# Optimization experiments

Hardware: AMD Instinct MI355X
Metric: run time of the kernel (lower is better)

The kernel has to match this reference:

```python
import jax, jax.numpy as jnp
from jax import lax
import numpy as np

D_MODEL = 1024
BATCH = 2
SEQ = 8192
DEPTH = 2

CTX_LEN = 256
GRID_W = 64
EPS = 1e-6

GLA_HEADS = 4
GLA_DK = 32
GLA_DV = 64
GLA_QK = GLA_HEADS * GLA_DK
W_GLA = GLA_HEADS * GLA_DV
GLA_RANK = 16
GLA_TAU = 16.0
GLA_CHUNK = 64
GLA_GATE_BIAS = 2.0
FFT_GROUPS = 4
FFT_DG = 64
W_FFT = FFT_GROUPS * FFT_DG
W_CONV = 256
CONV_WIDTH = 3
POOL_WINDOWS = (2, 4, 8, 16)
POOL_GROUPS = 4
POOL_DG = 64
W_POOL = POOL_GROUPS * POOL_DG
D_MIX = W_GLA + W_FFT + W_CONV + W_POOL
D_FF = 2816

COL_SIZES = (GLA_QK, W_GLA, GLA_RANK, GLA_RANK, GLA_QK, W_GLA, W_FFT, W_CONV, W_CONV, W_CONV, W_POOL)
D_IN = sum(COL_SIZES)
SPLITS = tuple(int(s) for s in np.cumsum(COL_SIZES)[:-1])
KVA_COLS = GLA_QK + W_GLA + 2 * GLA_RANK


def rmsnorm(x, g):
    xf = x.astype(jnp.float32)
    y = xf * lax.rsqrt(jnp.mean(xf * xf, axis=-1, keepdims=True) + EPS)
    return (y * g.astype(jnp.float32)).astype(x.dtype)


def on_grid(fn, u, grid):
    if not grid:
        return fn(u)
    b, n, ch = u.shape
    rows = n // GRID_W
    return fn(u.reshape(b, rows, GRID_W, ch)).reshape(b, n, ch)


def dwconv3(u, w, bias):
    pad = [(0, 0)] * (u.ndim - 2) + [(1, 1), (0, 0)]
    up = jnp.pad(u, pad)
    return up[..., :-2, :] * w[0] + up[..., 1:-1, :] * w[1] + up[..., 2:, :] * w[2] + bias


def pool_minus_self(u, window):
    n = u.shape[-2]
    t = np.arange(n)
    lo = np.clip(t - window // 2, 0, n - 1)
    hi = np.clip(t + window // 2 - 1, 0, n - 1)
    count = jnp.asarray((hi - lo + 1).astype(np.float32)[:, None])
    uf = u.astype(jnp.float32)
    cs = jnp.cumsum(uf, axis=-2)
    cs = jnp.concatenate([jnp.zeros_like(cs[..., :1, :]), cs], axis=-2)
    total = jnp.take(cs, hi + 1, axis=-2) - jnp.take(cs, lo, axis=-2)
    return (total / count - uf).astype(u.dtype)


def pool_mixer(u, w_pool, scale, grid):
    def f(z):
        return jnp.concatenate(
            [pool_minus_self(z[..., i * POOL_DG:(i + 1) * POOL_DG], w) for i, w in enumerate(POOL_WINDOWS)],
            axis=-1)
    p = on_grid(f, u, grid)
    b, n, _ = u.shape
    y = jnp.einsum('bngc,gcd->bngd', p.reshape(b, n, POOL_GROUPS, POOL_DG), w_pool)
    return y.reshape(b, n, W_POOL) * scale


def fourier_mixer(u, w_f):
    b, n, _ = u.shape
    uf = u.astype(jnp.float32).reshape(b, n, FFT_GROUPS, FFT_DG)
    f = jnp.fft.fft2(uf, axes=(1, 3), norm='ortho').real.astype(u.dtype)
    y = jnp.einsum('bngc,gcd->bngd', f, w_f)
    return y.reshape(b, n, W_FFT)


def gla_kv_decay(p_k, p_v, p_af, p_ab, w_a2, b_a2):
    b, n, _ = p_k.shape
    k = p_k.astype(jnp.float32).reshape(b, n, GLA_HEADS, GLA_DK)
    v = p_v.astype(jnp.float32).reshape(b, n, GLA_HEADS, GLA_DV)
    la_f = jax.nn.log_sigmoid((p_af @ w_a2[0] + b_a2[0]).astype(jnp.float32)) / GLA_TAU
    la_b = jax.nn.log_sigmoid((p_ab @ w_a2[1] + b_a2[1]).astype(jnp.float32)) / GLA_TAU
    return (k, v, la_f.reshape(b, n, GLA_HEADS, GLA_DK), la_b.reshape(b, n, GLA_HEADS, GLA_DK))


def gla_chunked(q, k, v, log_a, h0):
    b, n, h, dk = q.shape
    dv = v.shape[-1]
    nc = n // GLA_CHUNK
    causal = np.tril(np.ones((GLA_CHUNK, GLA_CHUNK), dtype=bool))[None, :, :, None, None]

    def to_chunks(t):
        return t.reshape(b, nc, GLA_CHUNK, h, t.shape[-1]).swapaxes(0, 1)

    def step(state, inp):
        qc, kc, vc, ac = inp
        cum = jnp.cumsum(ac, axis=1)
        o_inter = jnp.einsum('bihk,bhkv->bihv', qc * jnp.exp(cum), state)
        diff = cum[:, :, None] - cum[:, None, :]
        decay = jnp.where(causal, jnp.exp(jnp.minimum(diff, 0.0)), 0.0)
        attn = jnp.einsum('bihk,bjhk,bijhk->bhij', qc, kc, decay)
        o_intra = jnp.einsum('bhij,bjhv->bihv', attn, vc)
        last = cum[:, -1]
        k_dec = kc * jnp.exp(last[:, None] - cum)
        new_state = state * jnp.exp(last)[..., None] + jnp.einsum('bjhk,bjhv->bhkv', k_dec, vc)
        return new_state, o_intra + o_inter

    state, o = lax.scan(step, h0, (to_chunks(q), to_chunks(k), to_chunks(v), to_chunks(log_a)))
    return o.swapaxes(0, 1).reshape(b, n, h, dv), state


def gla_final_state(k, v, log_a):
    cum = jnp.cumsum(log_a, axis=1)
    return jnp.einsum('blhk,blhv->bhkv', k * jnp.exp(cum[:, -1:] - cum), v)


def mixers(p, grid, h0_f, h0_b, w_a2, b_a2, gla_g, fft_w, conv_w, conv_b, pool_w, pool_scale):
    p_k, p_v, p_af, p_ab, p_q, p_g, p_fft, p_h, p_bg, p_cg, p_pool = jnp.split(p, SPLITS, axis=-1)
    b, n, _ = p.shape
    k, v, la_f, la_b = gla_kv_decay(p_k, p_v, p_af, p_ab, w_a2, b_a2)
    q = p_q.astype(jnp.float32).reshape(b, n, GLA_HEADS, GLA_DK) * (GLA_DK ** -0.5)
    o_f, s_f = gla_chunked(q, k, v, la_f, h0_f)
    o_b, s_b = gla_chunked(jnp.flip(q, 1), jnp.flip(k, 1), jnp.flip(v, 1), jnp.flip(la_b, 1), h0_b)
    o = rmsnorm(o_f + jnp.flip(o_b, 1), gla_g)
    o = o * jax.nn.silu(p_g.astype(jnp.float32).reshape(b, n, GLA_HEADS, GLA_DV))
    y_gla = o.reshape(b, n, W_GLA).astype(p.dtype)
    y_fft = fourier_mixer(p_fft, fft_w)
    y_conv = p_bg * on_grid(lambda z: dwconv3(z, conv_w, conv_b), p_cg * p_h, grid)
    y_pool = pool_mixer(p_pool, pool_w, pool_scale, grid)
    return jnp.concatenate([y_gla, y_fft, y_conv, y_pool], axis=-1), (s_f, s_b)


def conv_ffn(h, grid, w_up, cw, cb, w_down):
    a, u = jnp.split(h @ w_up, 2, axis=-1)
    a = on_grid(lambda z: dwconv3(z, cw, cb), a, grid)
    return (jax.nn.silu(a) * u) @ w_down


def setup_inputs(seed: int = 0) -> dict:
    key = jax.random.key(seed)
    ks = jax.random.split(key, 23)
    D = D_MODEL

    def nrm(k, shape, scale):
        return jax.random.normal(k, shape, jnp.float32) * scale

    return {
        'x': nrm(ks[0], (BATCH, SEQ, D), 1.0),
        'c': nrm(ks[1], (BATCH, D), 1.0),
        'ctx': nrm(ks[2], (BATCH, CTX_LEN, D), 1.0),
        'c_ctx': nrm(ks[3], (D,), 1.0),
        'norm1_g': 1.0 + nrm(ks[4], (DEPTH, D), 0.02),
        'norm2_g': 1.0 + nrm(ks[5], (DEPTH, D), 0.02),
        'w_mod': nrm(ks[6], (DEPTH, D, 6 * D), 0.5 * D ** -0.5),
        'b_mod': nrm(ks[7], (DEPTH, 6 * D), 0.02),
        'w_in': nrm(ks[8], (DEPTH, D, D_IN), D ** -0.5),
        'gla_w_a2': nrm(ks[9], (DEPTH, 2, GLA_RANK, GLA_QK), GLA_RANK ** -0.5),
        'gla_b_a2': GLA_GATE_BIAS + nrm(ks[10], (DEPTH, 2, GLA_QK), 0.1),
        'gla_norm_g': 1.0 + nrm(ks[11], (DEPTH, GLA_DV), 0.02),
        'fft_w': nrm(ks[12], (DEPTH, FFT_GROUPS, FFT_DG, FFT_DG), FFT_DG ** -0.5),
        'conv_w': nrm(ks[13], (DEPTH, CONV_WIDTH, W_CONV), CONV_WIDTH ** -0.5),
        'conv_b': nrm(ks[14], (DEPTH, W_CONV), 0.02),
        'pool_w': nrm(ks[15], (DEPTH, POOL_GROUPS, POOL_DG, POOL_DG), POOL_DG ** -0.5),
        'pool_scale': 1.0 + nrm(ks[16], (DEPTH, W_POOL), 0.1),
        'w_out': nrm(ks[17], (DEPTH, D_MIX, D), D_MIX ** -0.5),
        'ffn_w_up': nrm(ks[18], (DEPTH, D, 2 * D_FF), D ** -0.5),
        'ffn_conv_w': nrm(ks[19], (DEPTH, CONV_WIDTH, D_FF), CONV_WIDTH ** -0.5),
        'ffn_conv_b': nrm(ks[20], (DEPTH, D_FF), 0.02),
        'ffn_w_down': nrm(ks[21], (DEPTH, D_FF, D), D_FF ** -0.5),
        'final_norm_g': 1.0 + nrm(ks[22], (D,), 0.02),
    }


def reference(x, c, ctx, c_ctx, norm1_g, norm2_g, w_mod, b_mod, w_in, gla_w_a2, gla_b_a2, gla_norm_g,
              fft_w, conv_w, conv_b, pool_w, pool_scale, w_out, ffn_w_up, ffn_conv_w, ffn_conv_b,
              ffn_w_down, final_norm_g):
    D = D_MODEL
    s_lat = jax.nn.silu(c)
    s_ctx = jax.nn.silu(c_ctx)
    xc = ctx
    for i in range(DEPTH):
        last = i == DEPTH - 1
        if last:
            mod_c = s_ctx @ w_mod[i][:, :2 * D] + b_mod[i][:2 * D]
            csh1, csc1 = jnp.split(mod_c, 2)
            hc = rmsnorm(xc, norm1_g[i]) * (1 + csc1) + csh1
            pc = hc @ w_in[i][:, :KVA_COLS]
            pk, pv, paf, pab = jnp.split(pc, SPLITS[:3], axis=-1)
            k_c, v_c, la_f_c, la_b_c = gla_kv_decay(pk, pv, paf, pab, gla_w_a2[i], gla_b_a2[i])
            h_f = gla_final_state(k_c, v_c, la_f_c)
            h_b = gla_final_state(jnp.flip(k_c, 1), jnp.flip(v_c, 1), jnp.flip(la_b_c, 1))
        else:
            mod_c = s_ctx @ w_mod[i] + b_mod[i]
            csh1, csc1, cg1, csh2, csc2, cg2 = jnp.split(mod_c, 6)
            hc = rmsnorm(xc, norm1_g[i]) * (1 + csc1) + csh1
            zeros = jnp.zeros((xc.shape[0], GLA_HEADS, GLA_DK, GLA_DV), jnp.float32)
            yc, (h_f, h_b) = mixers(hc @ w_in[i], False, zeros, zeros, gla_w_a2[i], gla_b_a2[i],
                                    gla_norm_g[i], fft_w[i], conv_w[i], conv_b[i], pool_w[i], pool_scale[i])
            xc = xc + cg1 * (yc @ w_out[i])
            hc2 = rmsnorm(xc, norm2_g[i]) * (1 + csc2) + csh2
            xc = xc + cg2 * conv_ffn(hc2, False, ffn_w_up[i], ffn_conv_w[i], ffn_conv_b[i], ffn_w_down[i])
        mod = s_lat @ w_mod[i] + b_mod[i]
        sh1, sc1, g1, sh2, sc2, g2 = [m[:, None, :] for m in jnp.split(mod, 6, axis=-1)]
        hx = rmsnorm(x, norm1_g[i]) * (1 + sc1) + sh1
        yx, _ = mixers(hx @ w_in[i], True, h_f, h_b, gla_w_a2[i], gla_b_a2[i], gla_norm_g[i],
                       fft_w[i], conv_w[i], conv_b[i], pool_w[i], pool_scale[i])
        x = x + g1 * (yx @ w_out[i])
        hx2 = rmsnorm(x, norm2_g[i]) * (1 + sc2) + sh2
        x = x + g2 * conv_ffn(hx2, True, ffn_w_up[i], ffn_conv_w[i], ffn_conv_b[i], ffn_w_down[i])
    return rmsnorm(x, final_norm_g)
```

## Files before the change

kernel.hip:

```cpp
#include <hip/hip_runtime.h>
#include <hip/hip_cooperative_groups.h>
#include <cstdio>
#include <cstdint>
namespace cg = cooperative_groups;
namespace pg8 {
#define PG8_LAS __attribute__((address_space(3)))
typedef unsigned short bf16_t;
typedef short bf16x8 __attribute__((ext_vector_type(8)));
typedef float f32x4 __attribute__((ext_vector_type(4)));
typedef unsigned u32x4 __attribute__((ext_vector_type(4)));
constexpr int BM = 256, BK = 64, HALF = 128, HTB = HALF * BK * 2  , STAGE_BYTES = 8 * HTB, NXCD = 8, WGM = 8;

__host__ __device__ __forceinline__ int lds_byte(int r, int c) { const int st = (r >> 4) * 2 + (c >> 5), rr = r & 15, cc = c & 31, ob = rr * 64 + cc * 2; return st * 1024 + (ob ^ (((ob >> 9) & 1) << 5)); }
__host__ __device__ __forceinline__ void stage_rc(int b, int& R, int& C) { const int st = b / 1024, sb = b % 1024, swz = sb ^ (((sb >> 9) & 1) << 5); R = (st >> 1) * 16 + swz / 64; C = (st & 1) * 32 + (swz % 64) / 2; }
__host__ __device__ __forceinline__ int perm32(int rho) { const int n = rho >> 4, i = rho & 15; return 8 * (i >> 2) + 4 * n + (i & 3); }

struct Unit { int pm, pn, ks; };
struct Gemm { const bf16_t* A; const bf16_t* Bt; int M, N, K, ld; };

struct StaticOrder {
    int nM, nN, nwg, G, c;
    __host__ __device__ void init(int M, int N, int G_, int c_) { nM = M / BM; nN = N / BM; nwg = nM * nN; G = G_; c = c_; }
    __host__ __device__ bool next(int i, Unit& u) const {
        const long L = (long)i * G + c; if (L >= nwg) return false;
// ... 162 lines not shown
constexpr size_t WS_END = 255 * MiB;
static_assert(WS_W + 2 * W_LAYER_B <= WS_HX, "weights");
static_assert(WS_P + (size_t)MT * DFF * 2 <= WS_XC, "act");
constexpr int RING_BYTES = 131072, LDS_BYTES = 147456;

struct Params {
    const float *x, *c, *ctx, *c_ctx, *norm1_g, *norm2_g, *w_mod, *b_mod, *w_in, *w_a2, *b_a2, *gla_g, *fft_w, *conv_w, *conv_b, *pool_w,
        *pool_scale, *w_out, *w_up, *ffn_cw, *ffn_cb, *w_down, *final_g;
    float* out; unsigned char* ws;
};

typedef const __attribute__((address_space(4))) Params* PP;
__device__ __forceinline__ unsigned f2bf(float f) { unsigned u = __builtin_bit_cast(unsigned, f); return (u + 0x7fffu + ((u >> 16) & 1u)) >> 16; }
__device__ __forceinline__ unsigned pk2(float lo, float hi) { return f2bf(lo) | (f2bf(hi) << 16); }
__device__ __forceinline__ float bf2f(unsigned h) { return __builtin_bit_cast(float, h << 16); }
__device__ __forceinline__ float bflo(unsigned w) { return __builtin_bit_cast(float, w << 16); }
__device__ __forceinline__ float bfhi(unsigned w) { return __builtin_bit_cast(float, w & 0xffff0000u); }
__device__ __forceinline__ float shfl_f(float v, int src_lane) { return __builtin_bit_cast(float, __builtin_amdgcn_ds_bpermute(src_lane << 2, __builtin_bit_cast(int, v))); }
__device__ __forceinline__ float wave_sum(float v, int lane) {
#pragma unroll
    for (int o = 1; o < 64; o <<= 1) v += shfl_f(v, lane ^ o);
    return v;
}
__device__ __forceinline__ float silu_f(float x) { return x * __builtin_amdgcn_rcpf(1.f + __expf(-x)); }
__device__ __forceinline__ float cos_rev(float r) { return __builtin_amdgcn_cosf(r); }
__device__ __forceinline__ float sin_rev(float r) { return __builtin_amdgcn_sinf(r); }
__device__ __forceinline__ bf16x8 pack8(float a0, float a1, float a2, float a3, float a4, float a5, float a6, float a7) {
    u32x4 w; w.x = pk2(a0, a1); w.y = pk2(a2, a3); w.z = pk2(a4, a5); w.w = pk2(a6, a7); return __builtin_bit_cast(bf16x8, w);
}
#define MFMA16(a, b, c) __builtin_amdgcn_mfma_f32_16x16x32_bf16(a, b, c, 0, 0, 0)

struct EpiP {
    static constexpr bool PERM = true, AFTER_DRAIN = false;
    bf16* O; const float* ba2;
    __device__ __forceinline__ void operator()(const pg8::f32x4 (&acc)[2][2][4][2], const pg8::Unit& u, int wr, int wc, int fr, int fq) const {
        const int row0 = u.pm * 256 + wr * 64 + fr, col0 = u.pn * 256 + wc * 32 + 8 * fq;
        const bool la = (u.pn == 2);
#pragma unroll
        for (int ai = 0; ai < 2; ++ai)
#pragma unroll
            for (int m = 0; m < 4; ++m) { bf16* rowp = O + (size_t)(row0 + ai * 128 + m * 16) * NP + col0;
#pragma unroll
                for (int bj = 0; bj < 2; ++bj) { pg8::f32x4 v0 = acc[ai][bj][m][0], v1 = acc[ai][bj][m][1];
                    if (la) { const float* bp = ba2 + (col0 + bj * 128 - PLA); const f32x4 b0 = *(const f32x4*)bp, b1 = *(const f32x4*)(bp + 4);
#pragma unroll
                        for (int e = 0; e < 4; ++e) { float xa = v0[e] + b0[e], xb = v1[e] + b1[e];
                            v0[e] = (fminf(xa, 0.f) - __logf(1.f + __expf(-fabsf(xa)))) * 0.0625f; v1[e] = (fminf(xb, 0.f) - __logf(1.f + __expf(-fabsf(xb)))) * 0.0625f; } }
                    u32x4 w; w.x = pg8::cvt_pk_bf16(v0[0], v0[1]); w.y = pg8::cvt_pk_bf16(v0[2], v0[3]); w.z = pg8::cvt_pk_bf16(v1[0], v1[1]); w.w = pg8::cvt_pk_bf16(v1[2], v1[3]);
                    *(u32x4*)(rowp + bj * 128) = w; } }
    }
};
template <bool INB, bool OUTB>
struct EpiRes {
    static constexpr bool PERM = false, AFTER_DRAIN = false;
    const void* xin; void* out; const float* modg;
    __device__ __forceinline__ void operator()(const pg8::f32x4 (&acc)[2][2][4][2], const pg8::Unit& u, int wr, int wc, int fr, int fq) const {
        const int w = u.pm >> 5; const int cb = u.pn * 256 + wc * 32 + 4 * fq;
        f32x4 gv[2][2];
#pragma unroll
        for (int bj = 0; bj < 2; ++bj)
#pragma unroll
            for (int n = 0; n < 2; ++n) gv[bj][n] = *(const f32x4*)(modg + w * 6144 + cb + bj * 128 + 16 * n);
        constexpr int RG = INB ? 4 : 2;
#pragma unroll
        for (int ai = 0; ai < 2; ++ai)
#pragma unroll
            for (int mp = 0; mp < 4 / RG; ++mp) {
                u32x2 xb[RG][2][2]; f32x4 xf[INB ? 1 : RG][2][2];
#pragma unroll
                for (int mm = 0; mm < RG; ++mm) { const size_t ro = (size_t)(u.pm * 256 + ai * 128 + wr * 64 + (RG * mp + mm) * 16 + fr) * D + cb;
#pragma unroll
                    for (int bj = 0; bj < 2; ++bj)
#pragma unroll
                        for (int n = 0; n < 2; ++n) {
                            if (INB) xb[mm][bj][n] = *(const u32x2*)((const bf16*)xin + ro + bj * 128 + 16 * n);
                            else xf[INB ? 0 : mm][bj][n] = *(const f32x4*)((const float*)xin + ro + bj * 128 + 16 * n); } }
#pragma unroll
                for (int mm = 0; mm < RG; ++mm) { const int m = RG * mp + mm; const size_t ro = (size_t)(u.pm * 256 + ai * 128 + wr * 64 + m * 16 + fr) * D + cb;
#pragma unroll
                    for (int bj = 0; bj < 2; ++bj)
#pragma unroll
                        for (int n = 0; n < 2; ++n) { const pg8::f32x4 a = acc[ai][bj][m][n]; const f32x4 g4 = gv[bj][n]; f32x4 x;
                            if (INB) { const u32x2 t = xb[mm][bj][n]; x = (f32x4){bflo(t.x), bfhi(t.x), bflo(t.y), bfhi(t.y)}; } else x = xf[INB ? 0 : mm][bj][n];
                            f32x4 y; y[0] = x[0] + g4[0] * a[0]; y[1] = x[1] + g4[1] * a[1]; y[2] = x[2] + g4[2] * a[2]; y[3] = x[3] + g4[3] * a[3];
                            if (OUTB) { u32x2 pk; pk.x = pg8::cvt_pk_bf16(y[0], y[1]); pk.y = pg8::cvt_pk_bf16(y[2], y[3]); *(u32x2*)((bf16*)out + ro + bj * 128 + 16 * n) = pk; }
                            else *(f32x4*)((float*)out + ro + bj * 128 + 16 * n) = y; } }
            }
    }
};
struct EpiFinal {
    static constexpr bool PERM = false, AFTER_DRAIN = true;
    const bf16* xin; float* out; const float* modg; const float* gfin; float* slots; unsigned* cnt;
    __device__ __forceinline__ void fused(pg8::f32x4 (&acc)[2][2][4][2], const pg8::Unit& u, int wr, int wc, int fr, int fq, LAS unsigned char* lds, int wid, int lane) const {
        const int w = u.pm >> 5; const int cb = u.pn * 256 + wc * 32 + 4 * fq;
        LAS float* P = (LAS float*)lds;
        LAS float* S = (LAS float*)(lds + 4096);
        LAS unsigned* flag = (LAS unsigned*)(lds + 8192);
        f32x4 gv[2][2];
#pragma unroll
        for (int bj = 0; bj < 2; ++bj)
#pragma unroll
            for (int n = 0; n < 2; ++n) gv[bj][n] = *(const f32x4*)(modg + w * 6144 + cb + bj * 128 + 16 * n);
#pragma unroll
        for (int ai = 0; ai < 2; ++ai) {
            u32x2 xb[4][2][2];
#pragma unroll
            for (int m = 0; m < 4; ++m) { const size_t ro = (size_t)(u.pm * 256 + ai * 128 + wr * 64 + m * 16 + fr) * D + cb;
#pragma unroll
                for (int bj = 0; bj < 2; ++bj)
#pragma unroll
                    for (int n = 0; n < 2; ++n) xb[m][bj][n] = *(const u32x2*)(xin + ro + bj * 128 + 16 * n); }
#pragma unroll
            for (int m = 0; m < 4; ++m) { float sq = 0.f;
#pragma unroll
                for (int bj = 0; bj < 2; ++bj)
#pragma unroll
                    for (int n = 0; n < 2; ++n) { const u32x2 t = xb[m][bj][n]; const f32x4 g4 = gv[bj][n]; pg8::f32x4 a = acc[ai][bj][m][n];
                        a[0] = bflo(t.x) + g4[0] * a[0]; a[1] = bfhi(t.x) + g4[1] * a[1]; a[2] = bflo(t.y) + g4[2] * a[2]; a[3] = bfhi(t.y) + g4[3] * a[3];
                        acc[ai][bj][m][n] = a; sq += (a[0] * a[0] + a[1] * a[1]) + (a[2] * a[2] + a[3] * a[3]); }
                sq += shfl_f(sq, lane ^ 16); sq += shfl_f(sq, lane ^ 32);
                if (fq == 0) P[(ai * 128 + wr * 64 + m * 16 + fr) * 4 + wc] = sq; }
        }
        asm volatile("s_waitcnt lgkmcnt(0)" ::: "memory"); __builtin_amdgcn_s_barrier(); asm volatile("" ::: "memory");
        const int row = wid * 32 + (lane & 31);
        if (lane < 32) { const float t = (P[row * 4 + 0] + P[row * 4 + 1]) + (P[row * 4 + 2] + P[row * 4 + 3]);
            __hip_atomic_store(slots + ((size_t)(u.pm * 256 + row) * 4 + u.pn), t, __ATOMIC_RELAXED, __HIP_MEMORY_SCOPE_AGENT); }
        asm volatile("s_waitcnt vmcnt(0)" ::: "memory");
        if (lane == 0) (void)__hip_atomic_fetch_add(cnt + 64 * u.pm, 1u, __ATOMIC_RELAXED, __HIP_MEMORY_SCOPE_AGENT);
        if (wid == 0) { unsigned sp = 0;
            while ((unsigned)__builtin_amdgcn_readfirstlane((int)__hip_atomic_load(cnt + 64 * u.pm, __ATOMIC_RELAXED, __HIP_MEMORY_SCOPE_AGENT)) < 32u) { __builtin_amdgcn_s_sleep(2); if (++sp > (1u << 22)) break; }
            __builtin_amdgcn_fence(__ATOMIC_ACQUIRE, "agent");
            if (lane == 0) flag[0] = 1u; }
        asm volatile("s_waitcnt vmcnt(0) lgkmcnt(0)" ::: "memory"); __builtin_amdgcn_s_barrier(); asm volatile("" ::: "memory");
        if (lane < 32) { const float* sl = slots + (size_t)(u.pm * 256 + row) * 4; float t = 0.f;
#pragma unroll
            for (int q = 0; q < 4; ++q) t += __hip_atomic_load(sl + q, __ATOMIC_RELAXED, __HIP_MEMORY_SCOPE_AGENT);
            S[row] = 1.f / sqrtf(t * (1.f / D) + EPS); }
        asm volatile("s_waitcnt vmcnt(0) lgkmcnt(0)" ::: "memory"); __builtin_amdgcn_s_barrier(); asm volatile("" ::: "memory");
        f32x4 gf[2][2];
#pragma unroll
        for (int bj = 0; bj < 2; ++bj)
#pragma unroll
            for (int n = 0; n < 2; ++n) gf[bj][n] = *(const f32x4*)(gfin + cb + bj * 128 + 16 * n);
#pragma unroll
        for (int ai = 0; ai < 2; ++ai)
#pragma unroll
            for (int m = 0; m < 4; ++m) { const int r = ai * 128 + wr * 64 + m * 16 + fr; const float rs = S[r]; float* o = out + (size_t)(u.pm * 256 + r) * D + cb;
#pragma unroll
                for (int bj = 0; bj < 2; ++bj)
#pragma unroll
                    for (int n = 0; n < 2; ++n) { const pg8::f32x4 a = acc[ai][bj][m][n]; const f32x4 g4 = gf[bj][n];
                        *(f32x4*)(o + bj * 128 + 16 * n) = (f32x4){a[0] * rs * g4[0], a[1] * rs * g4[1], a[2] * rs * g4[2], a[3] * rs * g4[3]}; } }
    }
};
struct EpiUp {
    static constexpr bool PERM = true, AFTER_DRAIN = false;
    bf16* ACT; const float* cw; const float* cb;
    __device__ __forceinline__ void operator()(const pg8::f32x4 (&acc)[2][2][4][2], const pg8::Unit& u, int wr, int wc, int fr, int fq) const {
        const int hc0 = u.pn * 128 + wc * 32 + 8 * fq;
#pragma unroll
        for (int ai = 0; ai < 2; ++ai) { const int blk = ai * 2 + wr;
            float res[4][8];
#pragma unroll
            for (int n = 0; n < 2; ++n) {
                const f32x4 w0 = *(const f32x4*)(cw + hc0 + 4 * n), w1 = *(const f32x4*)(cw + DFF + hc0 + 4 * n), w2 = *(const f32x4*)(cw + 2 * DFF + hc0 + 4 * n), bb = *(const f32x4*)(cb + hc0 + 4 * n);
#pragma unroll
                for (int e = 0; e < 4; ++e) {
                    float xs[4], ps[4], ns[4]; const float bprev = 0.f, bnext = 0.f;
#pragma unroll
                    for (int m = 0; m < 4; ++m) { xs[m] = acc[ai][0][m][n][e]; ps[m] = __builtin_bit_cast(float, __builtin_amdgcn_update_dpp(0, __builtin_bit_cast(int, xs[m]), 0x121, 0xf, 0xf, false)); ns[m] = __builtin_bit_cast(float, __builtin_amdgcn_update_dpp(0, __builtin_bit_cast(int, xs[m]), 0x12f, 0xf, 0xf, false)); }
#pragma unroll
                    for (int m = 0; m < 4; ++m) {
                        const float oldp = (m > 0) ? ps[m > 0 ? m - 1 : 0] : bprev, oldn = (m < 3) ? ns[m < 3 ? m + 1 : 3] : bnext;
                        const float prev = __builtin_bit_cast(float, __builtin_amdgcn_update_dpp(__builtin_bit_cast(int, oldp), __builtin_bit_cast(int, xs[m]), 0x111, 0xf, 0xf, false));
                        const float next = __builtin_bit_cast(float, __builtin_amdgcn_update_dpp(__builtin_bit_cast(int, oldn), __builtin_bit_cast(int, xs[m]), 0x101, 0xf, 0xf, false));
                        const float a = w0[e] * prev + w1[e] * xs[m] + w2[e] * next + bb[e];
                        res[m][4 * n + e] = silu_f(a) * acc[ai][1][m][n][e];
                    }
                }
            }
#pragma unroll
            for (int m = 0; m < 4; ++m) { const int r = u.pm * 256 + ai * 128 + wr * 64 + m * 16 + fr;
                u32x4 w; w.x = pg8::cvt_pk_bf16(res[m][0], res[m][1]); w.y = pg8::cvt_pk_bf16(res[m][2], res[m][3]); w.z = pg8::cvt_pk_bf16(res[m][4], res[m][5]); w.w = pg8::cvt_pk_bf16(res[m][6], res[m][7]);
                *(u32x4*)(ACT + (size_t)r * DFF + hc0) = w; }
        }
    }
};
struct EpiUpCtx {
    static constexpr bool PERM = true, AFTER_DRAIN = false;
    bf16* ACT; const float* cw; const float* cb; LAS float* ex;
    __device__ __forceinline__ void operator()(const pg8::f32x4 (&acc)[2][2][4][2], const pg8::Unit& u, int wr, int wc, int fr, int fq) const {
        const int hc0 = u.pn * 128 + wc * 32 + 8 * fq;
            const int colw = wc * 32 + 8 * fq;
#pragma unroll
            for (int ai = 0; ai < 2; ++ai) { const int blk = ai * 2 + wr;
                if (fr == 0) {
#pragma unroll
                    for (int n = 0; n < 2; ++n)
#pragma unroll
                        for (int e = 0; e < 4; ++e) ex[(blk * 2 + 0) * 128 + colw + 4 * n + e] = acc[ai][0][0][n][e]; }
                if (fr == 15) {
#pragma unroll
                    for (int n = 0; n < 2; ++n)
#pragma unroll
                        for (int e = 0; e < 4; ++e) ex[(blk * 2 + 1) * 128 + colw + 4 * n + e] = acc[ai][0][3][n][e]; } }
            asm volatile("s_waitcnt lgkmcnt(0)" ::: "memory"); __builtin_amdgcn_s_barrier(); asm volatile("" ::: "memory");
#pragma unroll
// ... 798 lines not shown
#ifndef NO_CP
        REFRESH();
        for (int v = blockIdx.x; v < 512; v += F.G) { const int it = (v < 256) ? v : 256 + ((v + 248) & 255);
            if (it >= (L0() ? 264 : 256)) continue; convpool_item(p, F, l, it); }
#ifdef PR_CP
        __syncthreads(); REFRESH();
        for (int v = blockIdx.x; v < 512; v += F.G) { const int it = (v < 256) ? v : 256 + ((v + 248) & 255);
            if (it >= (L0() ? 264 : 256)) continue; convpool_item(p, F, l, it); }
#endif
#endif
        }
        GSYNC();
#ifdef PROBE_A
        REFRESH(); fft_stage2(F, l);
#endif
#ifndef NO_F2
        REFRESH();
        fft_stage2(F, l);
#ifdef PR_F2
        __syncthreads(); REFRESH();
        fft_stage2(F, l);
#endif
#endif
#ifndef NO_SC
        REFRESH();
        gla_scan(F);
#endif
        GSYNC();
#ifdef PROBE_A
        for (int rep_ = 0; rep_ < 2; ++rep_) {
#else
        {
#endif
#ifndef NO_GC
        REFRESH();
        for (int it = blockIdx.x; it < 256; it += F.G) gla_c_item<2>(p, F, l, it >> 7, 4 + (it & 127), 0);
        if (L0()) for (int j = blockIdx.x; j < 16; j += F.G) gla_c_item<1>(p, F, l, j >> 3, (j >> 1) & 3, j & 1);
        if (L0()) { if (F.G == 256) ctx_dft(F, F.gw - 256, 1 << 30); else ctx_dft(F, F.gw, F.NGW); }
#ifdef PR_GC
        __syncthreads(); REFRESH();
        for (int it = blockIdx.x; it < 256; it += F.G) gla_c_item<2>(p, F, l, it >> 7, 4 + (it & 127), 0);
#endif
#endif
        }
        GSYNC();
#ifndef NO_P6
        REFRESH();
        if (L0()) { pg8::Gemm g{F.YMIX, wout_t(p, l), MT, D, 256, D}; SplitOrder S; S.init(4, F.G, (int)blockIdx.x);
          EpiPartial E{(float*)(p->ws + WS_PART)};
          pg8::gemm_phase<EpiPartial, SplitOrder, false, false>(F.lds, g, S, E, F.tid); __syncthreads(); }
        REFRESH();
        { pg8::Gemm g{F.YMIX, wout_t(p, l), ML, D, D, D}; pg8::StaticOrder S; S.init(ML, D, F.G, (int)blockIdx.x);
          if (L0()) { EpiRes<false, true> E{p->x, p->out, F.MOD + l * 3 * 6144 + 2048}; pg8::gemm_phase<EpiRes<false, true>, pg8::StaticOrder, true, true>(F.lds, g, S, E, F.tid); }
          else { EpiRes<true, true> E{p->out, (F.G == 256) ? (void*)(p->ws + WS_XB2) : (void*)p->out, F.MOD + l * 3 * 6144 + 2048}; pg8::gemm_phase<EpiRes<true, true>, pg8::StaticOrder, true, true>(F.lds, g, S, E, F.tid); } }
#endif
        GSYNC();
#ifndef NO_P7
        REFRESH();
        norm_phase(p, F, l, 1, M6);
#ifdef PROBE_B
        REFRESH(); norm_phase(p, F, l, 1, M6);
#endif
#endif
        GSYNC();
#ifndef NO_P8
        REFRESH();
        { pg8::Gemm g{F.HX, wup_t(p, l), ML, NUP, D, D}; pg8::StaticOrder S; S.init(ML, NUP, F.G, (int)blockIdx.x);
          EpiUp E{F.ACT, p->ffn_cw + (size_t)l * 3 * DFF, p->ffn_cb + (size_t)l * DFF};
          pg8::gemm_phase<EpiUp, pg8::StaticOrder, true, true>(F.lds, g, S, E, F.tid);
        }
        if (L0()) { REFRESH(); __syncthreads();
          pg8::Gemm g{F.HX, wup_t(p, l), MT, NUP, D, D}; CtxOrder S; S.init(NUP, (int)blockIdx.x, 128);
          EpiUpCtx E{F.ACT, p->ffn_cw + (size_t)l * 3 * DFF, p->ffn_cb + (size_t)l * DFF, (LAS float*)(F.lds + RING_BYTES + 1024)};
          pg8::gemm_phase<EpiUpCtx, CtxOrder, true, false>(F.lds, g, S, E, F.tid); }
#endif
        GSYNC();
#ifndef NO_P9
        REFRESH();
        if (L0()) { pg8::Gemm g{F.ACT, wdn_t(p, l), MT, D, 256, DFF}; SplitOrder S; S.init(11, F.G, (int)blockIdx.x);
          EpiPartial E{(float*)(p->ws + WS_PART)};
          pg8::gemm_phase<EpiPartial, SplitOrder, false, false>(F.lds, g, S, E, F.tid); __syncthreads(); }
        REFRESH();
        { pg8::Gemm g{F.ACT, wdn_t(p, l), ML, D, DFF, DFF}; pg8::StaticOrder S; S.init(ML, D, F.G, (int)blockIdx.x);
          if (L0()) { EpiRes<true, true> E{p->out, p->out, F.MOD + l * 3 * 6144 + 5120}; pg8::gemm_phase<EpiRes<true, true>, pg8::StaticOrder, true, true>(F.lds, g, S, E, F.tid); }
          else if (F.G == 256) { EpiFinal E{(const bf16*)(p->ws + WS_XB2), p->out, F.MOD + l * 3 * 6144 + 5120, p->final_g, (float*)(p->ws + WS_SLOT), (unsigned*)(p->ws + WS_CTL) + CW_FIN};
            pg8::gemm_phase<EpiFinal, pg8::StaticOrder, false, true>(F.lds, g, S, E, F.tid); }
          else { EpiRes<true, false> E{p->out, p->ws + WS_HX, F.MOD + l * 3 * 6144 + 5120}; pg8::gemm_phase<EpiRes<true, false>, pg8::StaticOrder, true, true>(F.lds, g, S, E, F.tid); } }
#endif
        if (L0() || F.G != 256) GSYNC();
    }
        REFRESH();
    if (F.G != 256) final_norm(p, F);
}

extern "C" void kernel_launch(void* const* d_in, const int* in_sizes, int n_in, void* d_out, int out_size, void* d_ws, size_t ws_size, hipStream_t stream) {
    static int grid = 0;
    if (grid == 0) {
        if (n_in != 23 || in_sizes[0] != ML * D || out_size != ML * D || ws_size < WS_END) { fprintf(stderr, "kernel_launch: unexpected shapes / workspace (%d inputs, ws %zu)\n", n_in, ws_size); grid = -1; return; }
        int dev = 0, cus = 0, per_cu = 0;
        hipGetDevice(&dev); hipDeviceGetAttribute(&cus, hipDeviceAttributeMultiprocessorCount, dev);
        if (hipFuncSetAttribute((const void*)fwd_megakernel, hipFuncAttributeMaxDynamicSharedMemorySize, LDS_BYTES) != hipSuccess) { fprintf(stderr, "hipFuncSetAttribute failed\n"); grid = -1; return; }
        if (hipOccupancyMaxActiveBlocksPerMultiprocessor(&per_cu, (const void*)fwd_megakernel, 512, LDS_BYTES) != hipSuccess || per_cu < 1) per_cu = 1;
        (void)hipGetLastError();
        grid = cus * 1;
    }
    if (grid < 0) return;
    if (hipMemsetAsync((char*)d_ws + WS_CTL, 0, 32768, stream) != hipSuccess) { fprintf(stderr, "memset failed\n"); return; }
    Params p{};
    const float** pp = (const float**)&p;
    for (int i = 0; i < 23; ++i) pp[i] = (const float*)d_in[i];
    p.out = (float*)d_out; p.ws = (unsigned char*)d_ws;
    void* args[] = {&p};
    hipError_t e = hipLaunchCooperativeKernel((const void*)fwd_megakernel, dim3(grid), dim3(512), args, LDS_BYTES, stream);
    if (e != hipSuccess) fprintf(stderr, "cooperative launch failed: %s (grid %d)\n", hipGetErrorString(e), grid);
}
```

Before: 1.201 ms.

## Fuse second-layer residual add and norm2 modulation into output-projection epilogue

For layers after the first on a 256-block grid, the output-projection GEMM epilogue now adds the gated residual, writes the bf16 stream, and computes per-row sums of squares. Partial sums are exchanged across the four column tiles of each row block through global slots and a spin-wait counter. The epilogue then applies RMSNorm with the adaLN scale and shift to produce the FFN input directly. This removes a separate norm phase and one grid-wide sync per layer, at the cost of intra-GEMM spin waits between tiles sharing a row block and a larger control-region memset.

```diff
diff --git a/kernel.hip b/kernel.hip
--- a/kernel.hip
+++ b/kernel.hip
@@ -339,6 +339,74 @@
                         *(f32x4*)(o + bj * 128 + 16 * n) = (f32x4){a[0] * rs * g4[0], a[1] * rs * g4[1], a[2] * rs * g4[2], a[3] * rs * g4[3]}; } }
     }
 };
+struct EpiResNorm {
+    static constexpr bool PERM = false, AFTER_DRAIN = true;
+    const bf16* xin; bf16* xout; bf16* hout; const float* modg; const float* gn; const float* modn; float* slots; unsigned* cnt;
+    __device__ __forceinline__ void fused(pg8::f32x4 (&acc)[2][2][4][2], const pg8::Unit& u, int wr, int wc, int fr, int fq, LAS unsigned char* lds, int wid, int lane) const {
+        const int w = u.pm >> 5; const int cb = u.pn * 256 + wc * 32 + 4 * fq;
+        LAS float* P = (LAS float*)lds;
+        LAS float* S = (LAS float*)(lds + 4096);
+        LAS unsigned* flag = (LAS unsigned*)(lds + 8192);
+        f32x4 gv[2][2];
+#pragma unroll
+        for (int bj = 0; bj < 2; ++bj)
+#pragma unroll
+            for (int n = 0; n < 2; ++n) gv[bj][n] = *(const f32x4*)(modg + w * 6144 + cb + bj * 128 + 16 * n);
+#pragma unroll
+        for (int ai = 0; ai < 2; ++ai) {
+            u32x2 xb[4][2][2];
+#pragma unroll
+            for (int m = 0; m < 4; ++m) { const size_t ro = (size_t)(u.pm * 256 + ai * 128 + wr * 64 + m * 16 + fr) * D + cb;
+#pragma unroll
+                for (int bj = 0; bj < 2; ++bj)
+#pragma unroll
+                    for (int n = 0; n < 2; ++n) xb[m][bj][n] = *(const u32x2*)(xin + ro + bj * 128 + 16 * n); }
+#pragma unroll
+            for (int m = 0; m < 4; ++m) { float sq = 0.f;
+#pragma unroll
+                for (int bj = 0; bj < 2; ++bj)
+#pragma unroll
+                    for (int n = 0; n < 2; ++n) { const u32x2 t = xb[m][bj][n]; const f32x4 g4 = gv[bj][n]; pg8::f32x4 a = acc[ai][bj][m][n];
+                        a[0] = bflo(t.x) + g4[0] * a[0]; a[1] = bfhi(t.x) + g4[1] * a[1]; a[2] = bflo(t.y) + g4[2] * a[2]; a[3] = bfhi(t.y) + g4[3] * a[3];
+                        acc[ai][bj][m][n] = a; sq += (a[0] * a[0] + a[1] * a[1]) + (a[2] * a[2] + a[3] * a[3]);
+                        { u32x2 pk; pk.x = pg8::cvt_pk_bf16(a[0], a[1]); pk.y = pg8::cvt_pk_bf16(a[2], a[3]); *(u32x2*)(xout + (size_t)(u.pm * 256 + ai * 128 + wr * 64 + m * 16 + fr) * D + cb + bj * 128 + 16 * n) = pk; } }
+                sq += shfl_f(sq, lane ^ 16); sq += shfl_f(sq, lane ^ 32);
+                if (fq == 0) P[(ai * 128 + wr * 64 + m * 16 + fr) * 4 + wc] = sq; }
+        }
+        asm volatile("s_waitcnt lgkmcnt(0)" ::: "memory"); __builtin_amdgcn_s_barrier(); asm volatile("" ::: "memory");
+        const int row = wid * 32 + (lane & 31);
+        if (lane < 32) { const float t = (P[row * 4 + 0] + P[row * 4 + 1]) + (P[row * 4 + 2] + P[row * 4 + 3]);
+            __hip_atomic_store(slots + ((size_t)(u.pm * 256 + row) * 4 + u.pn), t, __ATOMIC_RELAXED, __HIP_MEMORY_SCOPE_AGENT); }
+        asm volatile("s_waitcnt vmcnt(0)" ::: "memory");
+        if (lane == 0) (void)__hip_atomic_fetch_add(cnt + 64 * u.pm, 1u, __ATOMIC_RELAXED, __HIP_MEMORY_SCOPE_AGENT);
+        if (wid == 0) { unsigned sp = 0;
+            while ((unsigned)__builtin_amdgcn_readfirstlane((int)__hip_atomic_load(cnt + 64 * u.pm, __ATOMIC_RELAXED, __HIP_MEMORY_SCOPE_AGENT)) < 32u) { __builtin_amdgcn_s_sleep(2); if (++sp > (1u << 22)) break; }
+            __builtin_amdgcn_fence(__ATOMIC_ACQUIRE, "agent");
+            if (lane == 0) flag[0] = 1u; }
+        asm volatile("s_waitcnt vmcnt(0) lgkmcnt(0)" ::: "memory"); __builtin_amdgcn_s_barrier(); asm volatile("" ::: "memory");
+        if (lane < 32) { const float* sl = slots + (size_t)(u.pm * 256 + row) * 4; float t = 0.f;
+#pragma unroll
+            for (int q = 0; q < 4; ++q) t += __hip_atomic_load(sl + q, __ATOMIC_RELAXED, __HIP_MEMORY_SCOPE_AGENT);
+            S[row] = 1.f / sqrtf(t * (1.f / D) + EPS); }
+        asm volatile("s_waitcnt vmcnt(0) lgkmcnt(0)" ::: "memory"); __builtin_amdgcn_s_barrier(); asm volatile("" ::: "memory");
+        f32x4 gm[2][2], shv[2][2];
+#pragma unroll
+        for (int bj = 0; bj < 2; ++bj)
+#pragma unroll
+            for (int n = 0; n < 2; ++n) { const int c = cb + bj * 128 + 16 * n; const f32x4 g4 = *(const f32x4*)(gn + c), s4 = *(const f32x4*)(modn + w * 6144 + 4096 + c);
+                shv[bj][n] = *(const f32x4*)(modn + w * 6144 + 3072 + c); gm[bj][n] = (f32x4){g4[0] * (1.f + s4[0]), g4[1] * (1.f + s4[1]), g4[2] * (1.f + s4[2]), g4[3] * (1.f + s4[3])}; }
+#pragma unroll
+        for (int ai = 0; ai < 2; ++ai)
+#pragma unroll
+            for (int m = 0; m < 4; ++m) { const int r = ai * 128 + wr * 64 + m * 16 + fr; const float rs = S[r]; bf16* o = hout + (size_t)(u.pm * 256 + r) * D + cb;
+#pragma unroll
+                for (int bj = 0; bj < 2; ++bj)
+#pragma unroll
+                    for (int n = 0; n < 2; ++n) { const pg8::f32x4 a = acc[ai][bj][m][n]; const f32x4 g4 = gm[bj][n], h4 = shv[bj][n];
+                        u32x2 pk; pk.x = pg8::cvt_pk_bf16(a[0] * rs * g4[0] + h4[0], a[1] * rs * g4[1] + h4[1]); pk.y = pg8::cvt_pk_bf16(a[2] * rs * g4[2] + h4[2], a[3] * rs * g4[3] + h4[3]);
+                        *(u32x2*)(o + bj * 128 + 16 * n) = pk; } }
+    }
+};
 struct EpiUp {
     static constexpr bool PERM = true, AFTER_DRAIN = false;
     bf16* ACT; const float* cw; const float* cb;
@@ -1243,17 +1311,12 @@
         REFRESH();
         { pg8::Gemm g{F.YMIX, wout_t(p, l), ML, D, D, D}; pg8::StaticOrder S; S.init(ML, D, F.G, (int)blockIdx.x);
           if (L0()) { EpiRes<false, true> E{p->x, p->out, F.MOD + l * 3 * 6144 + 2048}; pg8::gemm_phase<EpiRes<false, true>, pg8::StaticOrder, true, true>(F.lds, g, S, E, F.tid); }
-          else { EpiRes<true, true> E{p->out, (F.G == 256) ? (void*)(p->ws + WS_XB2) : (void*)p->out, F.MOD + l * 3 * 6144 + 2048}; pg8::gemm_phase<EpiRes<true, true>, pg8::StaticOrder, true, true>(F.lds, g, S, E, F.tid); } }
+          else if (F.G == 256) { EpiResNorm E{(const bf16*)p->out, (bf16*)(p->ws + WS_XB2), F.HX, F.MOD + l * 3 * 6144 + 2048, p->norm2_g + l * D, F.MOD + l * 3 * 6144, (float*)(p->ws + WS_SLOT) + 65536 * 2, (unsigned*)(p->ws + WS_CTL) + CW_FIN + 4096};
+            pg8::gemm_phase<EpiResNorm, pg8::StaticOrder, false, true>(F.lds, g, S, E, F.tid); }
+          else { EpiRes<true, true> E{p->out, p->out, F.MOD + l * 3 * 6144 + 2048}; pg8::gemm_phase<EpiRes<true, true>, pg8::StaticOrder, true, true>(F.lds, g, S, E, F.tid); } }
 #endif
         GSYNC();
-#ifndef NO_P7
-        REFRESH();
-        norm_phase(p, F, l, 1, M6);
-#ifdef PROBE_B
-        REFRESH(); norm_phase(p, F, l, 1, M6);
-#endif
-#endif
-        GSYNC();
+        if (L0() || F.G != 256) { REFRESH(); norm_phase(p, F, l, 1, M6); GSYNC(); }
 #ifndef NO_P8
         REFRESH();
         { pg8::Gemm g{F.HX, wup_t(p, l), ML, NUP, D, D}; pg8::StaticOrder S; S.init(ML, NUP, F.G, (int)blockIdx.x);
@@ -1296,7 +1359,7 @@
         grid = cus * 1;
     }
     if (grid < 0) return;
-    if (hipMemsetAsync((char*)d_ws + WS_CTL, 0, 32768, stream) != hipSuccess) { fprintf(stderr, "memset failed\n"); return; }
+    if (hipMemsetAsync((char*)d_ws + WS_CTL, 0, 65536, stream) != hipSuccess) { fprintf(stderr, "memset failed\n"); return; }
     Params p{};
     const float** pp = (const float**)&p;
     for (int i = 0; i < 23; ++i) pp[i] = (const float*)d_in[i];
```

After: 1.196 ms. Within noise of the previous version (-0.4%).

## Fuse post-attention residual with second RMSNorm into out-projection epilogue

Applied to the files above, without the earlier changes.

In the non-first layer on a 256-CU grid, the output-projection GEMM epilogue now adds the gated residual, does a cross-workgroup row reduction through slots and counters, and writes the adaLN-modulated normalized activations directly. This removes a separate norm phase and one grid-wide sync. Epilogues also switch to a permuted accumulator layout so each lane does 16-byte stores. The cost is spin-waiting between the tiles that share a row panel, plus a larger control memset.

```diff
diff --git a/kernel.hip b/kernel.hip
--- a/kernel.hip
+++ b/kernel.hip
@@ -238,105 +238,133 @@
 };
 template <bool INB, bool OUTB>
 struct EpiRes {
-    static constexpr bool PERM = false, AFTER_DRAIN = false;
+    static constexpr bool PERM = true, AFTER_DRAIN = false;
     const void* xin; void* out; const float* modg;
     __device__ __forceinline__ void operator()(const pg8::f32x4 (&acc)[2][2][4][2], const pg8::Unit& u, int wr, int wc, int fr, int fq) const {
-        const int w = u.pm >> 5; const int cb = u.pn * 256 + wc * 32 + 4 * fq;
+        const int w = u.pm >> 5; const int cb = u.pn * 256 + wc * 32 + 8 * fq;
         f32x4 gv[2][2];
 #pragma unroll
         for (int bj = 0; bj < 2; ++bj)
 #pragma unroll
-            for (int n = 0; n < 2; ++n) gv[bj][n] = *(const f32x4*)(modg + w * 6144 + cb + bj * 128 + 16 * n);
+            for (int n = 0; n < 2; ++n) gv[bj][n] = *(const f32x4*)(modg + w * 6144 + cb + bj * 128 + 4 * n);
         constexpr int RG = INB ? 4 : 2;
 #pragma unroll
         for (int ai = 0; ai < 2; ++ai)
 #pragma unroll
             for (int mp = 0; mp < 4 / RG; ++mp) {
-                u32x2 xb[RG][2][2]; f32x4 xf[INB ? 1 : RG][2][2];
+                u32x4 xb[RG][2]; f32x4 xf[INB ? 1 : RG][2][2];
 #pragma unroll
                 for (int mm = 0; mm < RG; ++mm) { const size_t ro = (size_t)(u.pm * 256 + ai * 128 + wr * 64 + (RG * mp + mm) * 16 + fr) * D + cb;
 #pragma unroll
-                    for (int bj = 0; bj < 2; ++bj)
-#pragma unroll
-                        for (int n = 0; n < 2; ++n) {
-                            if (INB) xb[mm][bj][n] = *(const u32x2*)((const bf16*)xin + ro + bj * 128 + 16 * n);
-                            else xf[INB ? 0 : mm][bj][n] = *(const f32x4*)((const float*)xin + ro + bj * 128 + 16 * n); } }
+                    for (int bj = 0; bj < 2; ++bj) {
+                        if (INB) xb[mm][bj] = *(const u32x4*)((const bf16*)xin + ro + bj * 128);
+                        else { xf[INB ? 0 : mm][bj][0] = *(const f32x4*)((const float*)xin + ro + bj * 128); xf[INB ? 0 : mm][bj][1] = *(const f32x4*)((const float*)xin + ro + bj * 128 + 4); } } }
 #pragma unroll
                 for (int mm = 0; mm < RG; ++mm) { const int m = RG * mp + mm; const size_t ro = (size_t)(u.pm * 256 + ai * 128 + wr * 64 + m * 16 + fr) * D + cb;
 #pragma unroll
-                    for (int bj = 0; bj < 2; ++bj)
-#pragma unroll
-                        for (int n = 0; n < 2; ++n) { const pg8::f32x4 a = acc[ai][bj][m][n]; const f32x4 g4 = gv[bj][n]; f32x4 x;
-                            if (INB) { const u32x2 t = xb[mm][bj][n]; x = (f32x4){bflo(t.x), bfhi(t.x), bflo(t.y), bfhi(t.y)}; } else x = xf[INB ? 0 : mm][bj][n];
-                            f32x4 y; y[0] = x[0] + g4[0] * a[0]; y[1] = x[1] + g4[1] * a[1]; y[2] = x[2] + g4[2] * a[2]; y[3] = x[3] + g4[3] * a[3];
-                            if (OUTB) { u32x2 pk; pk.x = pg8::cvt_pk_bf16(y[0], y[1]); pk.y = pg8::cvt_pk_bf16(y[2], y[3]); *(u32x2*)((bf16*)out + ro + bj * 128 + 16 * n) = pk; }
-                            else *(f32x4*)((float*)out + ro + bj * 128 + 16 * n) = y; } }
+                    for (int bj = 0; bj < 2; ++bj) { f32x4 x0, x1;
+                        if (INB) { const u32x4 t = xb[mm][bj]; x0 = (f32x4){bflo(t.x), bfhi(t.x), bflo(t.y), bfhi(t.y)}; x1 = (f32x4){bflo(t.z), bfhi(t.z), bflo(t.w), bfhi(t.w)}; }
+                        else { x0 = xf[INB ? 0 : mm][bj][0]; x1 = xf[INB ? 0 : mm][bj][1]; }
+                        const pg8::f32x4 a0 = acc[ai][bj][m][0], a1 = acc[ai][bj][m][1]; const f32x4 g0 = gv[bj][0], g1 = gv[bj][1];
+                        f32x4 y0, y1;
+#pragma unroll
+                        for (int e = 0; e < 4; ++e) { y0[e] = x0[e] + g0[e] * a0[e]; y1[e] = x1[e] + g1[e] * a1[e]; }
+                        if (OUTB) { u32x4 pk; pk.x = pg8::cvt_pk_bf16(y0[0], y0[1]); pk.y = pg8::cvt_pk_bf16(y0[2], y0[3]); pk.z = pg8::cvt_pk_bf16(y1[0], y1[1]); pk.w = pg8::cvt_pk_bf16(y1[2], y1[3]);
+                            *(u32x4*)((bf16*)out + ro + bj * 128) = pk; }
+                        else { *(f32x4*)((float*)out + ro + bj * 128) = y0; *(f32x4*)((float*)out + ro + bj * 128 + 4) = y1; } } }
             }
     }
 };
+template <bool STORE_X>
+__device__ __forceinline__ void panel_rms(pg8::f32x4 (&acc)[2][2][4][2], const pg8::Unit& u, int wr, int wc, int fr, int fq, LAS unsigned char* lds, int wid, int lane,
+                                          const bf16* xin, bf16* xout, const float* modg, float* slots, unsigned* cnt) {
+    const int w = u.pm >> 5; const int cb = u.pn * 256 + wc * 32 + 8 * fq;
+    LAS float* P = (LAS float*)lds;
+    LAS float* S = (LAS float*)(lds + 4096);
+    f32x4 gv[2][2];
+#pragma unroll
+    for (int bj = 0; bj < 2; ++bj)
+#pragma unroll
+        for (int n = 0; n < 2; ++n) gv[bj][n] = *(const f32x4*)(modg + w * 6144 + cb + bj * 128 + 4 * n);
+#pragma unroll
+    for (int ai = 0; ai < 2; ++ai) {
+        u32x4 xb[4][2];
+#pragma unroll
+        for (int m = 0; m < 4; ++m) { const size_t ro = (size_t)(u.pm * 256 + ai * 128 + wr * 64 + m * 16 + fr) * D + cb;
+#pragma unroll
+            for (int bj = 0; bj < 2; ++bj) xb[m][bj] = *(const u32x4*)(xin + ro + bj * 128); }
+#pragma unroll
+        for (int m = 0; m < 4; ++m) { float sq = 0.f; const size_t ro = (size_t)(u.pm * 256 + ai * 128 + wr * 64 + m * 16 + fr) * D + cb;
+#pragma unroll
+            for (int bj = 0; bj < 2; ++bj) { const u32x4 t = xb[m][bj]; const f32x4 g0 = gv[bj][0], g1 = gv[bj][1]; pg8::f32x4 a0 = acc[ai][bj][m][0], a1 = acc[ai][bj][m][1];
+                a0[0] = bflo(t.x) + g0[0] * a0[0]; a0[1] = bfhi(t.x) + g0[1] * a0[1]; a0[2] = bflo(t.y) + g0[2] * a0[2]; a0[3] = bfhi(t.y) + g0[3] * a0[3];
+                a1[0] = bflo(t.z) + g1[0] * a1[0]; a1[1] = bfhi(t.z) + g1[1] * a1[1]; a1[2] = bflo(t.w) + g1[2] * a1[2]; a1[3] = bfhi(t.w) + g1[3] * a1[3];
+                acc[ai][bj][m][0] = a0; acc[ai][bj][m][1] = a1;
+                sq += ((a0[0] * a0[0] + a0[1] * a0[1]) + (a0[2] * a0[2] + a0[3] * a0[3])) + ((a1[0] * a1[0] + a1[1] * a1[1]) + (a1[2] * a1[2] + a1[3] * a1[3]));
+                if (STORE_X) { u32x4 pk; pk.x = pg8::cvt_pk_bf16(a0[0], a0[1]); pk.y = pg8::cvt_pk_bf16(a0[2], a0[3]); pk.z = pg8::cvt_pk_bf16(a1[0], a1[1]); pk.w = pg8::cvt_pk_bf16(a1[2], a1[3]);
+                    *(u32x4*)(xout + ro + bj * 128) = pk; } }
+            sq += shfl_f(sq, lane ^ 16); sq += shfl_f(sq, lane ^ 32);
+            if (fq == 0) P[(ai * 128 + wr * 64 + m * 16 + fr) * 4 + wc] = sq; }
+    }
+    asm volatile("s_waitcnt lgkmcnt(0)" ::: "memory"); __builtin_amdgcn_s_barrier(); asm volatile("" ::: "memory");
+    const int row = wid * 32 + (lane & 31);
+    if (lane < 32) { const float t = (P[row * 4 + 0] + P[row * 4 + 1]) + (P[row * 4 + 2] + P[row * 4 + 3]);
+        __hip_atomic_store(slots + ((size_t)(u.pm * 256 + row) * 4 + u.pn), t, __ATOMIC_RELAXED, __HIP_MEMORY_SCOPE_AGENT); }
+    asm volatile("s_waitcnt vmcnt(0)" ::: "memory");
+    if (lane == 0) (void)__hip_atomic_fetch_add(cnt + 64 * u.pm, 1u, __ATOMIC_RELAXED, __HIP_MEMORY_SCOPE_AGENT);
+    if (wid == 0) { unsigned sp = 0;
+        while ((unsigned)__builtin_amdgcn_readfirstlane((int)__hip_atomic_load(cnt + 64 * u.pm, __ATOMIC_RELAXED, __HIP_MEMORY_SCOPE_AGENT)) < 32u) { __builtin_amdgcn_s_sleep(2); if (++sp > (1u << 22)) break; }
+        __builtin_amdgcn_fence(__ATOMIC_ACQUIRE, "agent"); }
+    asm volatile("s_waitcnt vmcnt(0) lgkmcnt(0)" ::: "memory"); __builtin_amdgcn_s_barrier(); asm volatile("" ::: "memory");
+    if (lane < 32) { const float* sl = slots + (size_t)(u.pm * 256 + row) * 4; float t = 0.f;
+#pragma unroll
+        for (int q = 0; q < 4; ++q) t += __hip_atomic_load(sl + q, __ATOMIC_RELAXED, __HIP_MEMORY_SCOPE_AGENT);
+        S[row] = 1.f / sqrtf(t * (1.f / D) + EPS); }
+    asm volatile("s_waitcnt vmcnt(0) lgkmcnt(0)" ::: "memory"); __builtin_amdgcn_s_barrier(); asm volatile("" ::: "memory");
+}
 struct EpiFinal {
-    static constexpr bool PERM = false, AFTER_DRAIN = true;
+    static constexpr bool PERM = true, AFTER_DRAIN = true;
     const bf16* xin; float* out; const float* modg; const float* gfin; float* slots; unsigned* cnt;
     __device__ __forceinline__ void fused(pg8::f32x4 (&acc)[2][2][4][2], const pg8::Unit& u, int wr, int wc, int fr, int fq, LAS unsigned char* lds, int wid, int lane) const {
-        const int w = u.pm >> 5; const int cb = u.pn * 256 + wc * 32 + 4 * fq;
-        LAS float* P = (LAS float*)lds;
-        LAS float* S = (LAS float*)(lds + 4096);
-        LAS unsigned* flag = (LAS unsigned*)(lds + 8192);
-        f32x4 gv[2][2];
+        panel_rms<false>(acc, u, wr, wc, fr, fq, lds, wid, lane, xin, nullptr, modg, slots, cnt);
+        const LAS float* S = (const LAS float*)(lds + 4096); const int cb = u.pn * 256 + wc * 32 + 8 * fq;
+        f32x4 gf[2][2];
 #pragma unroll
         for (int bj = 0; bj < 2; ++bj)
 #pragma unroll
-            for (int n = 0; n < 2; ++n) gv[bj][n] = *(const f32x4*)(modg + w * 6144 + cb + bj * 128 + 16 * n);
-#pragma unroll
-        for (int ai = 0; ai < 2; ++ai) {
-            u32x2 xb[4][2][2];
-#pragma unroll
-            for (int m = 0; m < 4; ++m) { const size_t ro = (size_t)(u.pm * 256 + ai * 128 + wr * 64 + m * 16 + fr) * D + cb;
+            for (int n = 0; n < 2; ++n) gf[bj][n] = *(const f32x4*)(gfin + cb + bj * 128 + 4 * n);
+#pragma unroll
+        for (int ai = 0; ai < 2; ++ai)
+#pragma unroll
+            for (int m = 0; m < 4; ++m) { const int r = ai * 128 + wr * 64 + m * 16 + fr; const float rs = S[r]; float* o = out + (size_t)(u.pm * 256 + r) * D + cb;
 #pragma unroll
                 for (int bj = 0; bj < 2; ++bj)
 #pragma unroll
-                    for (int n = 0; n < 2; ++n) xb[m][bj][n] = *(const u32x2*)(xin + ro + bj * 128 + 16 * n); }
-#pragma unroll
-            for (int m = 0; m < 4; ++m) { float sq = 0.f;
-#pragma unroll
-                for (int bj = 0; bj < 2; ++bj)
-#pragma unroll
-                    for (int n = 0; n < 2; ++n) { const u32x2 t = xb[m][bj][n]; const f32x4 g4 = gv[bj][n]; pg8::f32x4 a = acc[ai][bj][m][n];
-                        a[0] = bflo(t.x) + g4[0] * a[0]; a[1] = bfhi(t.x) + g4[1] * a[1]; a[2] = bflo(t.y) + g4[2] * a[2]; a[3] = bfhi(t.y) + g4[3] * a[3];
-                        acc[ai][bj][m][n] = a; sq += (a[0] * a[0] + a[1] * a[1]) + (a[2] * a[2] + a[3] * a[3]); }
-                sq += shfl_f(sq, lane ^ 16); sq += shfl_f(sq, lane ^ 32);
-                if (fq == 0) P[(ai * 128 + wr * 64 + m * 16 + fr) * 4 + wc] = sq; }
-        }
-        asm volatile("s_waitcnt lgkmcnt(0)" ::: "memory"); __builtin_amdgcn_s_barrier(); asm volatile("" ::: "memory");
-        const int row = wid * 32 + (lane & 31);
-        if (lane < 32) { const float t = (P[row * 4 + 0] + P[row * 4 + 1]) + (P[row * 4 + 2] + P[row * 4 + 3]);
-            __hip_atomic_store(slots + ((size_t)(u.pm * 256 + row) * 4 + u.pn), t, __ATOMIC_RELAXED, __HIP_MEMORY_SCOPE_AGENT); }
-        asm volatile("s_waitcnt vmcnt(0)" ::: "memory");
-        if (lane == 0) (void)__hip_atomic_fetch_add(cnt + 64 * u.pm, 1u, __ATOMIC_RELAXED, __HIP_MEMORY_SCOPE_AGENT);
-        if (wid == 0) { unsigned sp = 0;
-            while ((unsigned)__builtin_amdgcn_readfirstlane((int)__hip_atomic_load(cnt + 64 * u.pm, __ATOMIC_RELAXED, __HIP_MEMORY_SCOPE_AGENT)) < 32u) { __builtin_amdgcn_s_sleep(2); if (++sp > (1u << 22)) break; }
-            __builtin_amdgcn_fence(__ATOMIC_ACQUIRE, "agent");
-            if (lane == 0) flag[0] = 1u; }
-        asm volatile("s_waitcnt vmcnt(0) lgkmcnt(0)" ::: "memory"); __builtin_amdgcn_s_barrier(); asm volatile("" ::: "memory");
-        if (lane < 32) { const float* sl = slots + (size_t)(u.pm * 256 + row) * 4; float t = 0.f;
-#pragma unroll
-            for (int q = 0; q < 4; ++q) t += __hip_atomic_load(sl + q, __ATOMIC_RELAXED, __HIP_MEMORY_SCOPE_AGENT);
-            S[row] = 1.f / sqrtf(t * (1.f / D) + EPS); }
-        asm volatile("s_waitcnt vmcnt(0) lgkmcnt(0)" ::: "memory"); __builtin_amdgcn_s_barrier(); asm volatile("" ::: "memory");
-        f32x4 gf[2][2];
+                    for (int n = 0; n < 2; ++n) { const pg8::f32x4 a = acc[ai][bj][m][n]; const f32x4 g4 = gf[bj][n];
+                        *(f32x4*)(o + bj * 128 + 4 * n) = (f32x4){a[0] * rs * g4[0], a[1] * rs * g4[1], a[2] * rs * g4[2], a[3] * rs * g4[3]}; } }
+    }
+};
+struct EpiResNorm {
+    static constexpr bool PERM = true, AFTER_DRAIN = true;
+    const bf16* xin; bf16* xout; bf16* hout; const float* modg; const float* gn; const float* modn; float* slots; unsigned* cnt;
+    __device__ __forceinline__ void fused(pg8::f32x4 (&acc)[2][2][4][2], const pg8::Unit& u, int wr, int wc, int fr, int fq, LAS unsigned char* lds, int wid, int lane) const {
+        panel_rms<true>(acc, u, wr, wc, fr, fq, lds, wid, lane, xin, xout, modg, slots, cnt);
+        const LAS float* S = (const LAS float*)(lds + 4096); const int w = u.pm >> 5; const int cb = u.pn * 256 + wc * 32 + 8 * fq;
+        f32x4 gm[2][2], shv[2][2];
 #pragma unroll
         for (int bj = 0; bj < 2; ++bj)
 #pragma unroll
-            for (int n = 0; n < 2; ++n) gf[bj][n] = *(const f32x4*)(gfin + cb + bj * 128 + 16 * n);
+            for (int n = 0; n < 2; ++n) { const int c = cb + bj * 128 + 4 * n; const f32x4 g4 = *(const f32x4*)(gn + c), s4 = *(const f32x4*)(modn + w * 6144 + 4096 + c);
+                shv[bj][n] = *(const f32x4*)(modn + w * 6144 + 3072 + c); gm[bj][n] = (f32x4){g4[0] * (1.f + s4[0]), g4[1] * (1.f + s4[1]), g4[2] * (1.f + s4[2]), g4[3] * (1.f + s4[3])}; }
 #pragma unroll
         for (int ai = 0; ai < 2; ++ai)
 #pragma unroll
-            for (int m = 0; m < 4; ++m) { const int r = ai * 128 + wr * 64 + m * 16 + fr; const float rs = S[r]; float* o = out + (size_t)(u.pm * 256 + r) * D + cb;
-#pragma unroll
-                for (int bj = 0; bj < 2; ++bj)
-#pragma unroll
-                    for (int n = 0; n < 2; ++n) { const pg8::f32x4 a = acc[ai][bj][m][n]; const f32x4 g4 = gf[bj][n];
-                        *(f32x4*)(o + bj * 128 + 16 * n) = (f32x4){a[0] * rs * g4[0], a[1] * rs * g4[1], a[2] * rs * g4[2], a[3] * rs * g4[3]}; } }
+            for (int m = 0; m < 4; ++m) { const int r = ai * 128 + wr * 64 + m * 16 + fr; const float rs = S[r]; bf16* o = hout + (size_t)(u.pm * 256 + r) * D + cb;
+#pragma unroll
+                for (int bj = 0; bj < 2; ++bj) { const pg8::f32x4 a0 = acc[ai][bj][m][0], a1 = acc[ai][bj][m][1]; const f32x4 g0 = gm[bj][0], g1 = gm[bj][1], h0 = shv[bj][0], h1 = shv[bj][1];
+                    u32x4 pk; pk.x = pg8::cvt_pk_bf16(a0[0] * rs * g0[0] + h0[0], a0[1] * rs * g0[1] + h0[1]); pk.y = pg8::cvt_pk_bf16(a0[2] * rs * g0[2] + h0[2], a0[3] * rs * g0[3] + h0[3]);
+                    pk.z = pg8::cvt_pk_bf16(a1[0] * rs * g1[0] + h1[0], a1[1] * rs * g1[1] + h1[1]); pk.w = pg8::cvt_pk_bf16(a1[2] * rs * g1[2] + h1[2], a1[3] * rs * g1[3] + h1[3]);
+                    *(u32x4*)(o + bj * 128) = pk; } }
     }
 };
 struct EpiUp {
@@ -1243,17 +1271,12 @@
         REFRESH();
         { pg8::Gemm g{F.YMIX, wout_t(p, l), ML, D, D, D}; pg8::StaticOrder S; S.init(ML, D, F.G, (int)blockIdx.x);
           if (L0()) { EpiRes<false, true> E{p->x, p->out, F.MOD + l * 3 * 6144 + 2048}; pg8::gemm_phase<EpiRes<false, true>, pg8::StaticOrder, true, true>(F.lds, g, S, E, F.tid); }
-          else { EpiRes<true, true> E{p->out, (F.G == 256) ? (void*)(p->ws + WS_XB2) : (void*)p->out, F.MOD + l * 3 * 6144 + 2048}; pg8::gemm_phase<EpiRes<true, true>, pg8::StaticOrder, true, true>(F.lds, g, S, E, F.tid); } }
+          else if (F.G == 256) { EpiResNorm E{(const bf16*)p->out, (bf16*)(p->ws + WS_XB2), F.HX, F.MOD + l * 3 * 6144 + 2048, p->norm2_g + l * D, F.MOD + l * 3 * 6144, (float*)(p->ws + WS_SLOT) + 65536 * 2, (unsigned*)(p->ws + WS_CTL) + CW_FIN + 4096};
+            pg8::gemm_phase<EpiResNorm, pg8::StaticOrder, false, true>(F.lds, g, S, E, F.tid); }
+          else { EpiRes<true, true> E{p->out, p->out, F.MOD + l * 3 * 6144 + 2048}; pg8::gemm_phase<EpiRes<true, true>, pg8::StaticOrder, true, true>(F.lds, g, S, E, F.tid); } }
 #endif
         GSYNC();
-#ifndef NO_P7
-        REFRESH();
-        norm_phase(p, F, l, 1, M6);
-#ifdef PROBE_B
-        REFRESH(); norm_phase(p, F, l, 1, M6);
-#endif
-#endif
-        GSYNC();
+        if (L0() || F.G != 256) { REFRESH(); norm_phase(p, F, l, 1, M6); GSYNC(); }
 #ifndef NO_P8
         REFRESH();
         { pg8::Gemm g{F.HX, wup_t(p, l), ML, NUP, D, D}; pg8::StaticOrder S; S.init(ML, NUP, F.G, (int)blockIdx.x);
@@ -1296,7 +1319,7 @@
         grid = cus * 1;
     }
     if (grid < 0) return;
-    if (hipMemsetAsync((char*)d_ws + WS_CTL, 0, 32768, stream) != hipSuccess) { fprintf(stderr, "memset failed\n"); return; }
+    if (hipMemsetAsync((char*)d_ws + WS_CTL, 0, 65536, stream) != hipSuccess) { fprintf(stderr, "memset failed\n"); return; }
     Params p{};
     const float** pp = (const float**)&p;
     for (int i = 0; i < 23; ++i) pp[i] = (const float*)d_in[i];
```

New measurement: 1.172 ms. 1.02x faster.
